# Optimization experiments

Measured on AMD Instinct MI355X. Metric: run time of the kernel, lower is better.

Reference implementation:

```python
import math
import jax, jax.numpy as jnp
from jax import lax

D_MODEL = 1024
BATCH = 8
SEQ = 2048
DEPTH = 4
DEC_BATCH = 128
DEC_SEQ = 8
PAST_LEN = 16384

N_MIXERS = 3
N_LAYERS_A = (DEPTH + 2) // 3
N_LAYERS_B = (DEPTH + 1) // 3
N_LAYERS_C = DEPTH // 3
D_FF = 4 * D_MODEL
CONV_W = 4
NORM_EPS = 1e-6

D_LRU = D_MODEL
LRU_BLOCKS = 8
LRU_BLOCK = D_LRU // LRU_BLOCKS
LRU_C = 8.0

D_SSM = 2 * D_MODEL
SSM_HEADDIM = 64
SSM_HEADS = D_SSM // SSM_HEADDIM
SSM_GROUPS = 8
SSM_HPG = SSM_HEADS // SSM_GROUPS
SSM_STATE = 128
SSM_CONV_DIM = D_SSM + 2 * SSM_GROUPS * SSM_STATE
SSM_IN = D_SSM + SSM_CONV_DIM + SSM_HEADS
SSM_CHUNK = 128
SSM_NORM_EPS = 1e-5

RWKV_HEAD = 64
RWKV_HEADS = D_MODEL // RWKV_HEAD
D_DECAY_LORA = 64
D_AAA_LORA = 64
D_GATE_LORA = 128
GN_EPS = 64e-5


def rmsnorm(x, w):
    xf = x.astype(jnp.float32)
    y = xf * lax.rsqrt(jnp.mean(xf * xf, axis=-1, keepdims=True) + NORM_EPS)
    return (y * w.astype(jnp.float32)).astype(x.dtype)


def causal_conv(x, buf, w, b):
    L = x.shape[1]
    xp = jnp.concatenate([buf.astype(x.dtype), x], axis=1)
    y = b + xp[:, 0:L] * w[0]
    for k in range(1, CONV_W):
        y = y + xp[:, k:k + L] * w[k]
    return y, xp[:, -(CONV_W - 1):]


def _lin_combine(e1, e2):
    a1, b1 = e1
    a2, b2 = e2
    return a1 * a2, a2 * b1 + b2


def rglru_mixer(u, conv_buf, h0, start_pos, w_in, conv_w, conv_b, w_r, b_r, w_i, b_i, lam, w_out):
    bsz, L, _ = u.shape
    f32 = jnp.float32
    xb, gate = jnp.split(u @ w_in, 2, axis=-1)
    xc, new_buf = causal_conv(xb, conv_buf, conv_w, conv_b)
    xblk = xc.reshape(bsz, L, LRU_BLOCKS, LRU_BLOCK)
    r = jax.nn.sigmoid(jnp.einsum("blhi,hij->blhj", xblk, w_r).reshape(bsz, L, D_LRU) + b_r)
    i = jax.nn.sigmoid(jnp.einsum("blhi,hij->blhj", xblk, w_i).reshape(bsz, L, D_LRU) + b_i)
    log_a = -LRU_C * r.astype(f32) * jax.nn.softplus(-lam.astype(f32))
    reset = ((start_pos + jnp.arange(L)) == 0)[None, :, None]
    a = jnp.where(reset, 0.0, jnp.exp(log_a))
    mult = jnp.where(reset, 1.0, jnp.sqrt(-jnp.expm1(2.0 * log_a)))
    bterm = mult * (i * xc).astype(f32)
    bterm = bterm.at[:, 0].add(a[:, 0] * h0.astype(f32))
    _, h = lax.associative_scan(_lin_combine, (a, bterm), axis=1)
    y = (h * jax.nn.gelu(gate.astype(f32))).astype(u.dtype)
    return y @ w_out, new_buf, h[:, -1].astype(h0.dtype)


def ssd_chunked(x, dt, A, B, C, s0):
    f32 = jnp.float32
    bsz, L = x.shape[:2]
    q = SSM_CHUNK if L % SSM_CHUNK == 0 else L
    nc = L // q
    xc = x.reshape(bsz, nc, q, SSM_GROUPS, SSM_HPG, SSM_HEADDIM).astype(f32)
    dtc = dt.reshape(bsz, nc, q, SSM_GROUPS, SSM_HPG).astype(f32)
    Bc = B.reshape(bsz, nc, q, SSM_GROUPS, SSM_STATE).astype(f32)
    Cc = C.reshape(bsz, nc, q, SSM_GROUPS, SSM_STATE).astype(f32)
    acs = jnp.cumsum(dtc * A, axis=2)
    xdt = xc * dtc[..., None]
    seg = acs[:, :, :, None] - acs[:, :, None, :]
    mask = jnp.tril(jnp.ones((q, q), bool))[:, :, None, None]
    Ldec = jnp.exp(jnp.where(mask, seg, -jnp.inf))
    CB = jnp.einsum("bcign,bcjgn->bcijg", Cc, Bc)
    y_diag = jnp.einsum("bcijg,bcijge,bcjgep->bcigep", CB, Ldec, xdt)
    decay_end = jnp.exp(acs[:, :, -1:] - acs)
    st = jnp.einsum("bcjgn,bcjge,bcjgep->bcgepn", Bc, decay_end, xdt)
    chunk_decay = jnp.exp(acs[:, :, -1])

    def step(s, inp):
        dec, st_c = inp
        return s * dec[..., None, None] + st_c, s

    s_fin, s_start = lax.scan(step, s0.astype(f32),
                              (jnp.moveaxis(chunk_decay, 1, 0), jnp.moveaxis(st, 1, 0)))
    s_start = jnp.moveaxis(s_start, 0, 1)
    y_off = jnp.einsum("bcign,bcige,bcgepn->bcigep", Cc, jnp.exp(acs), s_start)
    y = (y_diag + y_off).reshape(bsz, L, SSM_GROUPS, SSM_HPG, SSM_HEADDIM)
    return y, s_fin


def mamba2_mixer(u, conv_buf, ssm0, w_in, conv_w, conv_b, dt_bias, a_log, d_skip, norm_w, w_out):
    bsz, L, _ = u.shape
    f32 = jnp.float32
    z, xbc, dt = jnp.split(u @ w_in, [D_SSM, D_SSM + SSM_CONV_DIM], axis=-1)
    xbc, new_buf = causal_conv(xbc, conv_buf, conv_w, conv_b)
    xbc = jax.nn.silu(xbc)
    xs, Bm, Cm = jnp.split(xbc, [D_SSM, D_SSM + SSM_GROUPS * SSM_STATE], axis=-1)
    xs = xs.reshape(bsz, L, SSM_GROUPS, SSM_HPG, SSM_HEADDIM)
    Bm = Bm.reshape(bsz, L, SSM_GROUPS, SSM_STATE)
    Cm = Cm.reshape(bsz, L, SSM_GROUPS, SSM_STATE)
    dt = jax.nn.softplus(dt.astype(f32) + dt_bias.astype(f32)).reshape(bsz, L, SSM_GROUPS, SSM_HPG)
    A = -jnp.exp(a_log.astype(f32)).reshape(SSM_GROUPS, SSM_HPG)
    s0 = ssm0.reshape(bsz, SSM_GROUPS, SSM_HPG, SSM_HEADDIM, SSM_STATE)
    y, s_fin = ssd_chunked(xs, dt, A, Bm, Cm, s0)
    y = y + d_skip.astype(f32).reshape(SSM_GROUPS, SSM_HPG, 1) * xs.astype(f32)
    yg = (y.reshape(bsz, L, D_SSM) * jax.nn.silu(z.astype(f32))).reshape(bsz, L, SSM_GROUPS, D_SSM // SSM_GROUPS)
    yg = yg * lax.rsqrt(jnp.mean(yg * yg, axis=-1, keepdims=True) + SSM_NORM_EPS)
    yg = (yg.reshape(bsz, L, D_SSM) * norm_w.astype(f32)).astype(u.dtype)
    s_fin = s_fin.reshape(bsz, SSM_HEADS, SSM_HEADDIM, SSM_STATE).astype(ssm0.dtype)
    return yg @ w_out, new_buf, s_fin


def rwkv7_mixer(u, shift0, wkv0, mu, w_rkv, w0, w_w1, w_w2, a0, w_a1, w_a2, w_g1, w_g2,
                k_k, k_a, r_k, lnx_w, lnx_b, w_out):
    bsz, L, _ = u.shape
    f32 = jnp.float32
    prev = jnp.concatenate([shift0[:, None].astype(u.dtype), u[:, :-1]], axis=1)
    xm = u[None] + (prev - u)[None] * mu[:, None, None, :]
    r, k, v = jnp.einsum("sbld,sde->sble", xm[:3], w_rkv)
    xw, xa, xg = xm[3], xm[4], xm[5]
    w_log = -jax.nn.softplus(-(w0 + jnp.tanh(xw @ w_w1) @ w_w2)) - 0.5
    decay = jnp.exp(-jnp.exp(w_log.astype(f32)))
    a = jax.nn.sigmoid(a0 + (xa @ w_a1) @ w_a2)
    g = jax.nn.sigmoid(xg @ w_g1) @ w_g2

    def heads(t):
        return t.reshape(bsz, L, RWKV_HEADS, RWKV_HEAD).astype(f32)

    kk = heads(k * k_k)
    kk = kk / jnp.maximum(jnp.linalg.norm(kk, axis=-1, keepdims=True), 1e-12)
    k = k * (1.0 + (a - 1.0) * k_a)
    r_h, k_h, v_h, a_h, w_h = heads(r), heads(k), heads(v), heads(a), heads(decay)

    def step(S, inp):
        r_t, k_t, v_t, kk_t, a_t, w_t = inp
        sa = jnp.einsum("bhvk,bhk->bhv", S, kk_t)
        S = (S * w_t[:, :, None, :] - sa[..., None] * (kk_t * a_t)[:, :, None, :]
             + v_t[..., None] * k_t[:, :, None, :])
        return S, jnp.einsum("bhvk,bhk->bhv", S, r_t)

    seq = tuple(jnp.moveaxis(t, 1, 0) for t in (r_h, k_h, v_h, kk, a_h, w_h))
    S_fin, o = lax.scan(step, wkv0.astype(f32), seq)
    o = jnp.moveaxis(o, 0, 1)
    mean = jnp.mean(o, axis=-1, keepdims=True)
    var = jnp.mean(jnp.square(o - mean), axis=-1, keepdims=True)
    o = ((o - mean) * lax.rsqrt(var + GN_EPS)).reshape(bsz, L, D_MODEL) * lnx_w + lnx_b
    bonus = (jnp.sum(r_h * k_h * r_k, axis=-1, keepdims=True) * v_h).reshape(bsz, L, D_MODEL)
    out = ((o + bonus) * g).astype(u.dtype)
    return out @ w_out, u[:, -1], S_fin.astype(wkv0.dtype)


def sqrelu_mlp(u, w1, w2):
    return jnp.square(jax.nn.relu(u @ w1)) @ w2


def run_trunk(x, lru_conv, lru_h, ssm_conv, ssm_state, rw_shift, rw_wkv, start_pos, p):
    n_lc, n_lh, n_sc, n_ss, n_rs, n_rw = [], [], [], [], [], []
    ia = ib = ic = 0
    for layer in range(DEPTH):
        u = rmsnorm(x, p["norm_mix"][layer])
        kind = layer % N_MIXERS
        if kind == 0:
            out, cb, h = rglru_mixer(u, lru_conv[ia], lru_h[ia], start_pos,
                                     p["lru_w_in"][ia], p["lru_conv_w"][ia], p["lru_conv_b"][ia],
                                     p["lru_w_r"][ia], p["lru_b_r"][ia], p["lru_w_i"][ia], p["lru_b_i"][ia],
                                     p["lru_lambda"][ia], p["lru_w_out"][ia])
            n_lc.append(cb)
            n_lh.append(h)
            ia += 1
        elif kind == 1:
            out, cb, s = mamba2_mixer(u, ssm_conv[ib], ssm_state[ib],
                                      p["ssm_w_in"][ib], p["ssm_conv_w"][ib], p["ssm_conv_b"][ib],
                                      p["ssm_dt_bias"][ib], p["ssm_a_log"][ib], p["ssm_d"][ib],
                                      p["ssm_norm_w"][ib], p["ssm_w_out"][ib])
            n_sc.append(cb)
            n_ss.append(s)
            ib += 1
        else:
            out, sh, S = rwkv7_mixer(u, rw_shift[ic], rw_wkv[ic],
                                     p["rwkv_mu"][ic], p["rwkv_w_rkv"][ic], p["rwkv_w0"][ic],
                                     p["rwkv_w_w1"][ic], p["rwkv_w_w2"][ic], p["rwkv_a0"][ic],
                                     p["rwkv_w_a1"][ic], p["rwkv_w_a2"][ic], p["rwkv_w_g1"][ic],
                                     p["rwkv_w_g2"][ic], p["rwkv_k_k"][ic], p["rwkv_k_a"][ic],
                                     p["rwkv_r_k"][ic], p["rwkv_lnx_w"][ic], p["rwkv_lnx_b"][ic],
                                     p["rwkv_w_out"][ic])
            n_rs.append(sh)
            n_rw.append(S)
            ic += 1
        x = x + out.astype(x.dtype)
        x = x + sqrelu_mlp(rmsnorm(x, p["norm_ffn"][layer]), p["ffn_w1"][layer], p["ffn_w2"][layer]).astype(x.dtype)
# ... rest of the reference not shown
```

## Files before the change

### kernel.hip

```cpp
#include <hip/hip_runtime.h>
#include <hip/hip_cooperative_groups.h>
#include <stdint.h>
#include <stdio.h>
#include <string.h>
namespace cg = cooperative_groups;

typedef unsigned short bf16_t;
typedef __attribute__((ext_vector_type(8))) short bf16x8;
typedef __attribute__((ext_vector_type(16))) float f32x16;

#define DI __device__ __forceinline__

constexpr int T_ = 17408;
constexpr int TP_ = 16384;
constexpr int NTHR = 256;
constexpr int MT_ = T_ / 128;

enum {
  I_XP = 0, I_XS, I_ST_LC, I_ST_LH, I_ST_SC, I_ST_SS, I_ST_RS, I_ST_RW,
  I_NMIX, I_NFFN, I_NFIN,
  I_LRU_WIN, I_LRU_CW, I_LRU_CB, I_LRU_WR, I_LRU_BR, I_LRU_WI, I_LRU_BI, I_LRU_LAM, I_LRU_WOUT,
  I_SSM_WIN, I_SSM_CW, I_SSM_CB, I_SSM_DTB, I_SSM_ALOG, I_SSM_D, I_SSM_NW, I_SSM_WOUT,
  I_RW_MU, I_RW_WRKV, I_RW_W0, I_RW_WW1, I_RW_WW2, I_RW_A0, I_RW_WA1, I_RW_WA2, I_RW_WG1, I_RW_WG2,
  I_RW_KK, I_RW_KA, I_RW_RK, I_RW_LNW, I_RW_LNB, I_RW_WOUT,
// ... 121 lines not shown
}
DI int opq(int x) { asm volatile("" : "+v"(x)); return x; }
#define TIDX opq((int)threadIdx.x)
DI f32x16 mfma32(bf16x8 a, bf16x8 b, f32x16 c) { return __builtin_amdgcn_mfma_f32_32x32x16_bf16(a, b, c, 0, 0, 0); }


#define XB_TMO      128
#define XB_XCNT(j)  (256  + 64 * (j))
#define XB_XSUB(j)  (1280 + 64 * (j))
#define XB_XGEN(j)  (2304 + 64 * (j))
#define XB_TOP      3328
#define XB_TOPGEN   3392
#define XCD_BAR_WORDS 3456
#define XB_SPIN_CAP (1u << 22)
#define LAS __attribute__((address_space(3)))
DI unsigned xb_ld(unsigned* p) { return __hip_atomic_load(p, __ATOMIC_RELAXED, __HIP_MEMORY_SCOPE_AGENT); }
DI unsigned xb_add(unsigned* p, unsigned v) { return __hip_atomic_fetch_add(p, v, __ATOMIC_RELAXED, __HIP_MEMORY_SCOPE_AGENT); }
DI unsigned xb_xcc_id() { return (unsigned)__builtin_amdgcn_s_getreg((3 << 11) | 20) & 0xFu; }
#define XB_SPIN(cond, bar) do { unsigned _sp = 0; while (cond) { __builtin_amdgcn_s_sleep(1); \
    if ((++_sp & 255u) == 0u) { if (xb_ld(&(bar)[XB_TMO])) break; if (_sp > XB_SPIN_CAP) { atomicAdd(&(bar)[XB_TMO], 1u); break; } } } } while (0)
struct XcdBarrier { unsigned* bar; unsigned x; volatile LAS unsigned* st; };
DI XcdBarrier xcd_barrier_post(unsigned* bar, volatile LAS unsigned* st) {
  XcdBarrier b; b.bar = bar; b.x = xb_xcc_id(); b.st = st;
  if (threadIdx.x == 0) (void)xb_add(&bar[XB_XCNT(b.x)], 1u);
  return b;
}
DI void xcd_barrier_complete(unsigned* bar, unsigned x, unsigned& nloc, unsigned& nx) {
  const unsigned G = gridDim.x * gridDim.y * gridDim.z;
  unsigned sum, cnt, mine, sp = 0u;
  for (;;) {
    sum = 0u; cnt = 0u; mine = 0u;
#pragma unroll
    for (unsigned j = 0; j < 16; ++j) { const unsigned c = xb_ld(&bar[XB_XCNT(j)]); sum += c; cnt += (c > 0u) ? 1u : 0u; mine = (j == x) ? c : mine; }
    if (sum == G) break;
    __builtin_amdgcn_s_sleep(1);
    if ((++sp & 255u) == 0u) { if (xb_ld(&bar[XB_TMO])) break; if (sp > XB_SPIN_CAP) { atomicAdd(&bar[XB_TMO], 1u); break; } }
  }
  nloc = mine > 0u ? mine : 1u; nx = cnt > 0u ? cnt : 1u;
}
DI void xcd_barrier(const XcdBarrier& b) {
  asm volatile("s_waitcnt vmcnt(0)" ::: "memory");
  __syncthreads();
  if (threadIdx.x == 0) {
    unsigned* bar = b.bar;
    __builtin_amdgcn_s_waitcnt(0);
    unsigned nloc = b.st[0], nx = b.st[1];
    if (nloc == 0u) { xcd_barrier_complete(bar, b.x, nloc, nx); b.st[0] = nloc; b.st[1] = nx; }
// ... 14 lines not shown
      __builtin_amdgcn_fence(__ATOMIC_ACQUIRE, "agent");
      asm volatile("s_waitcnt vmcnt(0)" ::: "memory");
    }
  }
  __syncthreads();
}

struct GJob {
  const bf16_t* A; const bf16_t* A2; const float* mu; const bf16_t* Bt;
  int lda, ldb, K, nvalid;
  void* o0; void* o1; const float* x0; const float* x1; const float* x2;
  int ldo, act;
};
enum { EPI_LRU_IN = 0, EPI_GATES, EPI_RESID, EPI_SSM_XBC, EPI_SSM_Z, EPI_FFN1, EPI_ST, EPI_DECAY, EPI_SIGB };

template <int EPI> DI void epi_elem(const GJob& j, int row, int col, float v) {
  if (EPI == EPI_LRU_IN) {
    if (col < 1024) ((bf16_t*)j.o0)[(size_t)row * 1024 + col] = f2bf(v);
    else ((bf16_t*)j.o1)[(size_t)row * 1024 + col - 1024] = f2bf(geluf_(v));
  } else if (EPI == EPI_RESID) {
    unsafeAtomicAdd((float*)j.o0 + (size_t)row * 1024 + col, v);
  } else if (EPI == EPI_SSM_XBC) {
    if (col < 4096) ((bf16_t*)j.o0)[(size_t)row * 4096 + col] = f2bf(v);
    else if (col < 4128) ((float*)j.o1)[(size_t)row * 32 + col - 4096] = softplusf_(v + j.x0[col - 4096]);
  } else if (EPI == EPI_SSM_Z) {
    bf16_t* y = (bf16_t*)j.o0 + (size_t)row * 2048 + col;
    *y = f2bf(bf2f(*y) * siluf_(v));
  } else if (EPI == EPI_FFN1) {
    float r = fmaxf(v, 0.f);
    ((bf16_t*)j.o0)[(size_t)row * 4096 + col] = f2bf(r * r);
  } else if (EPI == EPI_ST) {
    if (col < j.nvalid) {
      float r = v;
      if (j.act == 1) r = tanhf_(v); else if (j.act == 2) r = sigmoidf_(v);
      ((bf16_t*)j.o0)[(size_t)row * j.ldo + col] = f2bf(r);
    }
  } else if (EPI == EPI_DECAY) {
    float wl = -softplusf_(-(j.x0[col] + v)) - 0.5f;
    ((float*)j.o0)[(size_t)row * 1024 + col] = __expf(-__expf(wl));
  } else if (EPI == EPI_SIGB) {
    ((bf16_t*)j.o0)[(size_t)row * 1024 + col] = f2bf(sigmoidf_(j.x0[col] + v));
  }
}

template <int EPI, bool MIX>
DI void gemm_tile(const GJob& j, int m0, int n0, int kt0, int kt1, char* smem) {
  const int tid = TIDX, lane = tid & 63, w = tid >> 6;
// ... 19 lines not shown
  const uint4 z4 = make_uint4(0, 0, 0, 0);

#define LD1(s, i, kt)                                                                 \
  qa##s##i = *(const uint4*)(Ap + i * astep + (kt) * 64);                             \
  if (MIX) qc##s##i = *(const uint4*)(A2p + i * astep + (kt) * 64);                   \
  qb##s##i = z4;                                                                      \
  if (bv##i) qb##s##i = *(const uint4*)(Bp + i * bstep + (kt) * 64);
#define GLOAD(s, kt) { LD1(s, 0, kt) LD1(s, 1, kt) LD1(s, 2, kt) LD1(s, 3, kt) }
#define ST1(s, i, As_, Bs_)                                                           \
  if (MIX) {                                                                          \
    float f1[8], f2[8]; unpack8(qa##s##i, f1); unpack8(qc##s##i, f2);                 \
    _Pragma("unroll") for (int e = 0; e < 8; ++e) f1[e] = f1[e] + (f2[e] - f1[e]) * mu8[e]; \
    qa##s##i = pack8(f1);                                                             \
  }                                                                                   \
  *(uint4*)(As_ + (lrow + 32 * i) * 144 + kc * 16) = qa##s##i;                        \
  *(uint4*)(Bs_ + (lrow + 32 * i) * 144 + kc * 16) = qb##s##i;
#define SSTORE(s, kt, buf)                                                            \
  {                                                                                   \
    char* As_ = smem + (buf) * 36864; char* Bs_ = As_ + 18432;                        \
    float mu8[8];                                                                     \
    if (MIX) load8f(j.mu + (kt0 + (kt)) * 64 + kc * 8, mu8);                          \
    ST1(s, 0, As_, Bs_) ST1(s, 1, As_, Bs_) ST1(s, 2, As_, Bs_) ST1(s, 3, As_, Bs_)   \
  }
#define COMPUTE(buf)                                                                  \
  {                                                                                   \
    const char* As_ = smem + (buf) * 36864; const char* Bs_ = As_ + 18432;            \
    const char* ap = As_ + (wm * 64 + r32) * 144 + hh * 16;                           \
    const char* bp = Bs_ + (wn * 64 + r32) * 144 + hh * 16;                           \
    _Pragma("unroll") for (int ks = 0; ks < 4; ++ks) {                                \
      bf16x8 a0 = *(const bf16x8*)(ap + ks * 32);                                     \
      bf16x8 a1 = *(const bf16x8*)(ap + 32 * 144 + ks * 32);                          \
      bf16x8 b0 = *(const bf16x8*)(bp + ks * 32);                                     \
      bf16x8 b1 = *(const bf16x8*)(bp + 32 * 144 + ks * 32);                          \
      acc[0][0] = mfma32(a0, b0, acc[0][0]);                                          \
      acc[0][1] = mfma32(a0, b1, acc[0][1]);                                          \
      acc[1][0] = mfma32(a1, b0, acc[1][0]);                                          \
      acc[1][1] = mfma32(a1, b1, acc[1][1]);                                          \
    }                                                                                 \
  }

  qa10 = qa11 = qa12 = qa13 = qb10 = qb11 = qb12 = qb13 = z4;
  GLOAD(0, 0);
  if (nk > 1) GLOAD(1, 1);
  SSTORE(0, 0, 0);
  __syncthreads();
  for (int i = 0; i < nk; i += 2) {
    if (!MIX && i + 2 < nk) GLOAD(0, i + 2);
    COMPUTE(0);
    if (i + 1 < nk) SSTORE(1, i + 1, 1);
    if (MIX && i + 2 < nk) GLOAD(0, i + 2);
    __syncthreads();
    if (i + 1 >= nk) break;
    if (!MIX && i + 3 < nk) GLOAD(1, i + 3);
    COMPUTE(1);
    if (i + 2 < nk) SSTORE(0, i + 2, 0);
    if (MIX && i + 3 < nk) GLOAD(1, i + 3);
    __syncthreads();
  }
#undef LD1
#undef ST1
#undef GLOAD
#undef SSTORE
#undef COMPUTE

  if (EPI == EPI_GATES) {
    const int ch = (n0 >> 7) * 64 + wn * 32 + r32;
    const float br = j.x0[ch], bi = j.x1[ch];
    const float spl = softplusf_(-j.x2[ch]);
    const bf16_t* XC = (const bf16_t*)j.o1;
    float* AA = (float*)j.o0;
    float* BBp = AA + (size_t)T_ * 1024;
#pragma unroll
    for (int mi = 0; mi < 2; ++mi)
#pragma unroll
      for (int r = 0; r < 16; ++r) {
        const int row = m0 + wm * 64 + mi * 32 + (r & 3) + 8 * (r >> 2) + 4 * hh;
        const float rg = sigmoidf_(acc[mi][0][r] + br);
        const float ig = sigmoidf_(acc[mi][1][r] + bi);
        const float la = -8.f * rg * spl;
        const float xc = bf2f(XC[(size_t)row * 1024 + ch]);
        const bool reset = (row < TP_) && ((row & 2047) == 0);
        const float a = reset ? 0.f : __expf(la);
        const float mult = reset ? 1.f : sqrtf(fmaxf(-expm1f(2.f * la), 0.f));
        AA[(size_t)row * 1024 + ch] = a;
        BBp[(size_t)row * 1024 + ch] = mult * ig * xc;
      }
  } else {
#pragma unroll
    for (int mi = 0; mi < 2; ++mi)
#pragma unroll
      for (int ni = 0; ni < 2; ++ni)
#pragma unroll
        for (int r = 0; r < 16; ++r) {
          const int row = m0 + wm * 64 + mi * 32 + (r & 3) + 8 * (r >> 2) + 4 * hh;
          const int col = n0 + wn * 64 + ni * 32 + r32;
          epi_elem<EPI>(j, row, col, acc[mi][ni][r]);
        }
  }
}

DI int vblock() {
  const int G = gridDim.x, b = blockIdx.x;
  return ((G & 7) == 0) ? ((b & 7) * (G >> 3) + (b >> 3)) : b;
}
DI void tile_map(int L, int ntn, int& mt, int& nt) {
  if ((ntn & 7) == 0) {
    const int grp = L >> 6, loc = L & 63, gpr = ntn >> 3;
    const int gm = grp / gpr, gn = grp - gm * gpr;
    mt = gm * 8 + (loc >> 3); nt = gn * 8 + (loc & 7);
  } else { mt = L / ntn; nt = L - mt * ntn; }
}

template <int EPI, bool MIX>
DI void gemm_run(const GJob& j, int ntn, int& toff, char* smem) {
  const int G = gridDim.x;
  const int ntiles = MT_ * ntn;
  const int start = (int)((vblock() - (toff % G) + G) % G);
  const int nk = j.K >> 6;
  for (int tile = start; tile < ntiles; tile += G) {
    int mt, nt; tile_map(tile, ntn, mt, nt);
    gemm_tile<EPI, MIX>(j, mt * 128, nt * 128, 0, nk, smem);
  }
  toff += ntiles;
}

template <int EPI>
DI void gemm_streamk(const GJob& j, int ntn, char* smem) {
  const int G = gridDim.x;
  const int nk = j.K >> 6;
  const int total = MT_ * ntn * nk;
  const int per = (total + G - 1) / G;
  int s0 = vblock() * per;
  const int s1 = min(s0 + per, total);
  while (s0 < s1) {
    const int tile = s0 / nk, k0 = s0 - tile * nk;
    const int k1 = min(nk, k0 + (s1 - s0));
    int mt, nt; tile_map(tile, ntn, mt, nt);
    gemm_tile<EPI, false>(j, mt * 128, nt * 128, k0, k1, smem);
    s0 += k1 - k0;
  }
}

DI GJob mkjob(const bf16_t* A, int lda, const bf16_t* Bt, int ldb, int K, int nvalid) {
  GJob j;
  j.A = A; j.A2 = nullptr; j.mu = nullptr; j.Bt = Bt; j.lda = lda; j.ldb = ldb; j.K = K; j.nvalid = nvalid;
  j.o0 = nullptr; j.o1 = nullptr; j.x0 = nullptr; j.x1 = nullptr; j.x2 = nullptr; j.ldo = 0; j.act = 0;
  return j;
}

struct TJob { const float* src; bf16_t* dst; int K, N, src_ld, kind, n_off; };

DI TJob get_tjob(const Params& p, int j) {
  bf16_t* wt = (bf16_t*)(p.ws + W_WT);
  TJob o; o.kind = 0; o.n_off = 0;
  if (j < 36) {
    const int ia = j / 18, r = j % 18;
    if (r == 0) { o.src = p.in[I_LRU_WIN] + (size_t)ia * 1024 * 2048; o.dst = wt + WA_IN + (size_t)ia * 2048 * 1024; o.K = 1024; o.N = 2048; o.src_ld = 2048; }
    else if (r == 1) { o.src = p.in[I_LRU_WOUT] + (size_t)ia * 1024 * 1024; o.dst = wt + WA_OUT + (size_t)ia * 1024 * 1024; o.K = 1024; o.N = 1024; o.src_ld = 1024; }
    else {
      const int isI = (r >= 10) ? 1 : 0; const int h = (r - 2) & 7;
      o.src = p.in[isI ? I_LRU_WI : I_LRU_WR] + ((size_t)ia * 8 + h) * 128 * 128;
      o.dst = wt + WA_G + (size_t)ia * 2048 * 128; o.K = 128; o.N = 128; o.src_ld = 128; o.kind = 1 + isI; o.n_off = h * 128;
// ... 560 lines not shown
  }
#define PHR(rep, ...)                                               \
  {                                                                 \
    if (ph >= p.ph_begin && ph < p.ph_end) {                        \
      for (int rep_ = 0; rep_ < (rep); ++rep_) {                    \
        __VA_ARGS__;                                                \
        xcd_barrier(xb);                                            \
      }                                                             \
    }                                                               \
    ++ph;                                                           \
  }
#define PH_LAST(...)                                                \
  {                                                                 \
    if (ph >= p.ph_begin && ph < p.ph_end) { __VA_ARGS__; }         \
    ++ph;                                                           \
  }
  bf16_t* wt = (bf16_t*)(p.ws + W_WT);
  bf16_t* U = (bf16_t*)(p.ws + W_U);
  float* X = (float*)(p.ws + W_X);

  {
    if (ph >= p.ph_begin && ph < p.ph_end) { ph_prologue(p, smem); grid.sync(); }
    ++ph;
  }

#pragma nounroll
  for (int layer = 0; layer < 4; ++layer) {
    const int kind = layer % 3;
    PHR(REP_MISC, ph_rmsnorm(p, kind == 2 ? 1 : 0, p.in[I_NMIX] + layer * 1024));
    if (kind == 0) {
      const int ia = layer / 3;
      PHR(REP_GEMM, {
        GJob j = mkjob(U, 1024, wt + WA_IN + (size_t)ia * 2048 * 1024, 1024, 1024, 2048);
        j.o0 = p.ws + SA_XB; j.o1 = p.ws + SA_GT;
        int toff = 0; gemm_run<EPI_LRU_IN, false>(j, 16, toff, smem);
      });
      PHR(REP_MISC, (ph_conv<1024, false>((const bf16_t*)(p.ws + SA_XB), (bf16_t*)(p.ws + SA_XC),
                               p.in[I_LRU_CW] + (size_t)ia * 4 * 1024, p.in[I_LRU_CB] + (size_t)ia * 1024,
                               p.in[I_ST_LC] + (size_t)ia * 128 * 3 * 1024,
                               p.out + O_LC_P + (size_t)ia * 8 * 3 * 1024, p.out + O_LC_S + (size_t)ia * 128 * 3 * 1024)));
      PHR(REP_GEMM, {
        const int G = gridDim.x;
        for (int tile = blockIdx.x; tile < MT_ * 16; tile += G) {
          const int mt = tile >> 4, jt = tile & 15;
          GJob j = mkjob((const bf16_t*)(p.ws + SA_XC) + (jt >> 1) * 128, 1024,
                         wt + WA_G + (size_t)ia * 2048 * 128, 128, 128, 2048);
          j.o0 = p.ws + SA_AA; j.o1 = p.ws + SA_XC;
          j.x0 = p.in[I_LRU_BR] + ia * 1024; j.x1 = p.in[I_LRU_BI] + ia * 1024; j.x2 = p.in[I_LRU_LAM] + ia * 1024;
          gemm_tile<EPI_GATES, false>(j, mt * 128, jt * 128, 0, 2, smem);
        }
      });
      PHR(REP_MISC, ph_lru_scan1(p));
      PH(ph_lru_scan2(p, ia));
      PH({
        GJob j = mkjob((const bf16_t*)(p.ws + SA_GT), 1024, wt + WA_OUT + (size_t)ia * 1024 * 1024, 1024, 1024, 1024);
        j.o0 = X;
        gemm_streamk<EPI_RESID>(j, 8, smem);
      });
    } else if (kind == 1) {
      PHR(REP_GEMM, {
        GJob j = mkjob(U, 1024, wt + WB_XBC, 1024, 1024, 4128);
        j.o0 = p.ws + SB_XBCP; j.o1 = p.ws + SB_DT; j.x0 = p.in[I_SSM_DTB];
        int toff = 0; gemm_run<EPI_SSM_XBC, false>(j, 33, toff, smem);
      });
      PHR(REP_MISC, (ph_conv<4096, true>((const bf16_t*)(p.ws + SB_XBCP), (bf16_t*)(p.ws + SB_XBC),
                              p.in[I_SSM_CW], p.in[I_SSM_CB], p.in[I_ST_SC],
                              p.out + O_SC_P, p.out + O_SC_S)));
      PHR(REP_SSD, ph_ssd(p, smem));
      PH({
        GJob j = mkjob(U, 1024, wt + WB_Z, 1024, 1024, 2048);
        j.o0 = p.ws + SB_Y;
        int toff = 0; gemm_run<EPI_SSM_Z, false>(j, 16, toff, smem);
      });
      PH(ph_gnorm(p));
      PH({
        GJob j = mkjob((const bf16_t*)(p.ws + SB_Y), 2048, wt + WB_OUT, 2048, 2048, 1024);
        j.o0 = X;
        gemm_streamk<EPI_RESID>(j, 8, smem);
      });
    } else {
      PHR(REP_GEMM, {
        int toff = 0;
        for (int s = 0; s < 3; ++s) {
          GJob j = mkjob(U, 1024, wt + WC_RKV + (size_t)s * 1024 * 1024, 1024, 1024, 1024);
          j.A2 = (const bf16_t*)(p.ws + SC_UP); j.mu = p.in[I_RW_MU] + s * 1024;
          j.o0 = p.ws + SC_R + (size_t)s * SZ_TD2; j.ldo = 1024; j.act = 0;
          gemm_run<EPI_ST, true>(j, 8, toff, smem);
        }
        for (int s = 0; s < 3; ++s) {
          const int nv = (s == 2) ? 128 : 64;
          GJob j = mkjob(U, 1024, wt + WC_L1 + (size_t)s * 64 * 1024, 1024, 1024, nv);
          j.A2 = (const bf16_t*)(p.ws + SC_UP); j.mu = p.in[I_RW_MU] + (3 + s) * 1024;
          j.o0 = p.ws + SC_LH + (size_t)s * 64 * 2; j.ldo = 256; j.act = (s == 0) ? 1 : (s == 2 ? 2 : 0);
          gemm_run<EPI_ST, true>(j, 1, toff, smem);
        }
      });
      PHR(REP_GEMM, {
        int toff = 0;
        const bf16_t* LH = (const bf16_t*)(p.ws + SC_LH);
        {
          GJob j = mkjob(LH, 256, wt + WC_W2, 64, 64, 1024);
          j.o0 = p.ws + SC_WD; j.x0 = p.in[I_RW_W0];
          gemm_run<EPI_DECAY, false>(j, 8, toff, smem);
        }
        {
          GJob j = mkjob(LH + 64, 256, wt + WC_A2, 64, 64, 1024);
          j.o0 = p.ws + SC_AA; j.x0 = p.in[I_RW_A0];
          gemm_run<EPI_SIGB, false>(j, 8, toff, smem);
        }
        {
          GJob j = mkjob(LH + 128, 256, wt + WC_G2, 128, 128, 1024);
          j.o0 = p.ws + SC_G; j.ldo = 1024; j.act = 0;
          gemm_run<EPI_ST, false>(j, 8, toff, smem);
        }
      });
      PHR(REP_WKV, ph_wkv<8>(p, smem));
      PHR(REP_MISC, ph_wkv_post(p));
      PH({
        GJob j = mkjob(U, 1024, wt + WC_OUT, 1024, 1024, 1024);
        j.o0 = X;
        gemm_streamk<EPI_RESID>(j, 8, smem);
      });
    }
    PHR(REP_MISC, ph_rmsnorm(p, 0, p.in[I_NFFN] + layer * 1024));
    PHR(REP_GEMM, {
      GJob j = mkjob(U, 1024, wt + WF_1 + (size_t)layer * 4096 * 1024, 1024, 1024, 4096);
      j.o0 = p.ws + S_HB;
      int toff = 0; gemm_run<EPI_FFN1, false>(j, 32, toff, smem);
    });
    PH({
      GJob j = mkjob((const bf16_t*)(p.ws + S_HB), 4096, wt + WF_2 + (size_t)layer * 4096 * 1024, 4096, 4096, 1024);
      j.o0 = X;
      gemm_streamk<EPI_RESID>(j, 8, smem);
    });
  }
  PH_LAST(ph_rmsnorm(p, 2, p.in[I_NFIN]));
#undef PH
#undef PH_LAST
}

extern "C" void kernel_launch(void* const* d_in, const int* in_sizes, int n_in, void* d_out, int out_size,
                              void* d_ws, size_t ws_size, hipStream_t stream) {
  Params p;
  memset(&p, 0, sizeof(p));
  for (int i = 0; i < N_IN; ++i) p.in[i] = (const float*)d_in[i];
  p.out = (float*)d_out;
  p.ws = (char*)d_ws;
  p.ph_begin = 0;
  p.ph_end = 1000;
  static int grid_blocks = 0;
  if (!grid_blocks) {
    int dev = 0, cus = 0, per_cu = 0;
    hipGetDevice(&dev);
    hipDeviceGetAttribute(&cus, hipDeviceAttributeMultiprocessorCount, dev);
    hipOccupancyMaxActiveBlocksPerMultiprocessor(&per_cu, mega, NTHR, 0);
    if (per_cu > 2) per_cu = 2;
    if (per_cu < 1) per_cu = 1;
    grid_blocks = cus * per_cu;
  }
  if (ws_size < (size_t)536870912) fprintf(stderr, "workspace too small: %zu\n", ws_size);
  (void)hipMemsetAsync((char*)d_ws + W_BAR, 0, XCD_BAR_WORDS * 4, stream);
  void* args[] = {&p};
  hipError_t e = hipLaunchCooperativeKernel((void*)mega, dim3(grid_blocks), dim3(NTHR), args, 0, stream);
  if (e != hipSuccess) fprintf(stderr, "cooperative launch failed: %s (grid %d)\n", hipGetErrorString(e), grid_blocks);
}
```

Measured before the change: 7.095 ms.

## Add async global-to-LDS DMA GEMM tile with 128x256 tiles and flagged stream-K fixup

Adds a new GEMM tile path that loads A/B straight into LDS with global_load_lds, uses a triple-buffered 32-wide K pipeline and 128x256 tiles, and routes all non-mix GEMMs and stream-K residual GEMMs through it. Stream-K partial tiles are now ordered by per-tile epoch flags, so the k0==0 owner waits for the partials before its atomic residual add. Block-to-tile mapping now uses an XCD-aware virtual block id taken from the barrier counters. The old tile loop also gets explicit sched_barrier interleaving and a restructured double-buffer loop. The aim is to cut VGPR staging and LDS store overhead and improve B reuse, at the cost of more complex synchronization and risk of flag spins.

```diff
diff --git a/kernel.hip b/kernel.hip
--- a/kernel.hip
+++ b/kernel.hip
@@ -167,7 +167,7 @@
 struct XcdBarrier { unsigned* bar; unsigned x; volatile LAS unsigned* st; };
 DI XcdBarrier xcd_barrier_post(unsigned* bar, volatile LAS unsigned* st) {
   XcdBarrier b; b.bar = bar; b.x = xb_xcc_id(); b.st = st;
-  if (threadIdx.x == 0) (void)xb_add(&bar[XB_XCNT(b.x)], 1u);
+  if (threadIdx.x == 0) st[2] = xb_add(&bar[XB_XCNT(b.x)], 1u);
   return b;
 }
 DI void xcd_barrier_complete(unsigned* bar, unsigned x, unsigned& nloc, unsigned& nx) {
@@ -228,7 +228,6 @@
     unsafeAtomicAdd((float*)j.o0 + (size_t)row * 1024 + col, v);
   } else if (EPI == EPI_SSM_XBC) {
     if (col < 4096) ((bf16_t*)j.o0)[(size_t)row * 4096 + col] = f2bf(v);
-    else if (col < 4128) ((float*)j.o1)[(size_t)row * 32 + col - 4096] = softplusf_(v + j.x0[col - 4096]);
   } else if (EPI == EPI_SSM_Z) {
     bf16_t* y = (bf16_t*)j.o0 + (size_t)row * 2048 + col;
     *y = f2bf(bf2f(*y) * siluf_(v));
@@ -294,43 +293,78 @@
     if (MIX) load8f(j.mu + (kt0 + (kt)) * 64 + kc * 8, mu8);                          \
     ST1(s, 0, As_, Bs_) ST1(s, 1, As_, Bs_) ST1(s, 2, As_, Bs_) ST1(s, 3, As_, Bs_)   \
   }
+#define LOADF(F, ks)                                                                  \
+  bf16x8 F##a0 = *(const bf16x8*)(ap + (ks) * 32);                                    \
+  bf16x8 F##a1 = *(const bf16x8*)(ap + 32 * 144 + (ks) * 32);                         \
+  bf16x8 F##b0 = *(const bf16x8*)(bp + (ks) * 32);                                    \
+  bf16x8 F##b1 = *(const bf16x8*)(bp + 32 * 144 + (ks) * 32);
+#define MFMA4(F)                                                                      \
+  acc[0][0] = mfma32(F##a0, F##b0, acc[0][0]);                                        \
+  acc[0][1] = mfma32(F##a0, F##b1, acc[0][1]);                                        \
+  acc[1][0] = mfma32(F##a1, F##b0, acc[1][0]);                                        \
+  acc[1][1] = mfma32(F##a1, F##b1, acc[1][1]);
 #define COMPUTE(buf)                                                                  \
   {                                                                                   \
     const char* As_ = smem + (buf) * 36864; const char* Bs_ = As_ + 18432;            \
     const char* ap = As_ + (wm * 64 + r32) * 144 + hh * 16;                           \
     const char* bp = Bs_ + (wn * 64 + r32) * 144 + hh * 16;                           \
-    _Pragma("unroll") for (int ks = 0; ks < 4; ++ks) {                                \
-      bf16x8 a0 = *(const bf16x8*)(ap + ks * 32);                                     \
-      bf16x8 a1 = *(const bf16x8*)(ap + 32 * 144 + ks * 32);                          \
-      bf16x8 b0 = *(const bf16x8*)(bp + ks * 32);                                     \
-      bf16x8 b1 = *(const bf16x8*)(bp + 32 * 144 + ks * 32);                          \
-      acc[0][0] = mfma32(a0, b0, acc[0][0]);                                          \
-      acc[0][1] = mfma32(a0, b1, acc[0][1]);                                          \
-      acc[1][0] = mfma32(a1, b0, acc[1][0]);                                          \
-      acc[1][1] = mfma32(a1, b1, acc[1][1]);                                          \
-    }                                                                                 \
+    LOADF(f0, 0) LOADF(f1, 1)                                                         \
+    __builtin_amdgcn_sched_barrier(0);                                                \
+    MFMA4(f0)                                                                         \
+    LOADF(f2, 2)                                                                      \
+    __builtin_amdgcn_sched_barrier(0);                                                \
+    MFMA4(f1)                                                                         \
+    LOADF(f3, 3)                                                                      \
+    __builtin_amdgcn_sched_barrier(0);                                                \
+    MFMA4(f2)                                                                         \
+    __builtin_amdgcn_sched_barrier(0);                                                \
+    MFMA4(f3)                                                                         \
+    __builtin_amdgcn_sched_barrier(0);                                                \
   }
 
   qa10 = qa11 = qa12 = qa13 = qb10 = qb11 = qb12 = qb13 = z4;
-  GLOAD(0, 0);
-  if (nk > 1) GLOAD(1, 1);
-  SSTORE(0, 0, 0);
-  __syncthreads();
-  for (int i = 0; i < nk; i += 2) {
-    if (!MIX && i + 2 < nk) GLOAD(0, i + 2);
+  if (MIX) {
+    GLOAD(0, 0);
+    SSTORE(0, 0, 0);
+    __syncthreads();
+    for (int i = 0; i < nk; ++i) {
+      if (i + 1 < nk) GLOAD(0, i + 1);
+      if (i & 1) { COMPUTE(1); } else { COMPUTE(0); }
+      if (i + 1 < nk) { if (i & 1) { SSTORE(0, i + 1, 0); } else { SSTORE(0, i + 1, 1); } }
+      __syncthreads();
+    }
+  } else if (nk == 1) {
+    GLOAD(0, 0);
+    SSTORE(0, 0, 0);
+    __syncthreads();
     COMPUTE(0);
-    if (i + 1 < nk) SSTORE(1, i + 1, 1);
-    if (MIX && i + 2 < nk) GLOAD(0, i + 2);
-    __syncthreads();
-    if (i + 1 >= nk) break;
-    if (!MIX && i + 3 < nk) GLOAD(1, i + 3);
+    __syncthreads();
+  } else {
+    GLOAD(0, 0);
+    GLOAD(1, 1);
+    SSTORE(0, 0, 0);
+    __syncthreads();
+#pragma unroll 1
+    for (int i = 0; i + 2 < nk; i += 2) {
+      GLOAD(0, i + 2);
+      COMPUTE(0);
+      SSTORE(1, i + 1, 1);
+      __syncthreads();
+      GLOAD(1, i + 3);
+      COMPUTE(1);
+      SSTORE(0, i + 2, 0);
+      __syncthreads();
+    }
+    COMPUTE(0);
+    SSTORE(1, nk - 1, 1);
+    __syncthreads();
     COMPUTE(1);
-    if (i + 2 < nk) SSTORE(0, i + 2, 0);
-    if (MIX && i + 3 < nk) GLOAD(1, i + 3);
     __syncthreads();
   }
 #undef LD1
 #undef ST1
+#undef LOADF
+#undef MFMA4
 #undef GLOAD
 #undef SSTORE
 #undef COMPUTE
@@ -367,49 +401,223 @@
           const int row = m0 + wm * 64 + mi * 32 + (r & 3) + 8 * (r >> 2) + 4 * hh;
           const int col = n0 + wn * 64 + ni * 32 + r32;
           epi_elem<EPI>(j, row, col, acc[mi][ni][r]);
+          if ((r & 7) == 7) __builtin_amdgcn_sched_barrier(0);
         }
   }
 }
 
-DI int vblock() {
-  const int G = gridDim.x, b = blockIdx.x;
-  return ((G & 7) == 0) ? ((b & 7) * (G >> 3) + (b >> 3)) : b;
-}
+constexpr int DSLOT = 24576;
+template <int EPI>
+DI void gemm_tile_dma(const GJob& j, int m0, int n0, int k0, int k1, char* smem, unsigned* wflag = nullptr, unsigned epoch = 0u) {
+  const int tid = TIDX, lane = tid & 63, w = tid >> 6;
+  const int wm = w >> 1, wn = w & 1, r32 = lane & 31, hh = lane >> 5;
+  f32x16 acc[2][4];
+#pragma unroll
+  for (int a = 0; a < 2; ++a)
+#pragma unroll
+    for (int b = 0; b < 4; ++b)
+#pragma unroll
+      for (int r = 0; r < 16; ++r) acc[a][b][r] = 0.f;
+  const int nk = k1 - k0;
+  const int dr = lane >> 2;
+  const int dc = (lane & 3) ^ ((lane >> 4) & 3);
+  const int nlim = j.nvalid - 1;
+  const size_t kofs = (size_t)k0 * 32 + dc * 8;
+  const bf16_t* gA0 = j.A + (size_t)(m0 + 32 * w + dr) * j.lda + kofs;
+  const bf16_t* gA1 = j.A + (size_t)(m0 + 32 * w + 16 + dr) * j.lda + kofs;
+  const bf16_t* gB0 = j.Bt + (size_t)min(n0 + 64 * w + dr, nlim) * j.ldb + kofs;
+  const bf16_t* gB1 = j.Bt + (size_t)min(n0 + 64 * w + 16 + dr, nlim) * j.ldb + kofs;
+  const bf16_t* gB2 = j.Bt + (size_t)min(n0 + 64 * w + 32 + dr, nlim) * j.ldb + kofs;
+  const bf16_t* gB3 = j.Bt + (size_t)min(n0 + 64 * w + 48 + dr, nlim) * j.ldb + kofs;
+  char* ldsA = smem + (2 * w) * 1024 + lane * 16;
+  char* ldsB = smem + 8192 + (4 * w) * 1024 + lane * 16;
+  const unsigned lbase = (unsigned)(unsigned long long)(LAS char*)smem;
+  const int fsw = (r32 >> 2) & 3;
+  const unsigned pa = (unsigned)((wm * 64 + r32) * 64), pb = (unsigned)(8192 + (wn * 128 + r32) * 64);
+  const unsigned po0 = (unsigned)(((hh) ^ fsw) * 16), po1 = (unsigned)(((2 + hh) ^ fsw) * 16);
+
+#define ISSUE(kt, slot)                                                                          \
+  {                                                                                              \
+    const int ko_ = (kt) * 32;                                                                   \
+    char* la_ = ldsA + (slot) * DSLOT; char* lb_ = ldsB + (slot) * DSLOT;                        \
+    __builtin_amdgcn_global_load_lds((const unsigned*)(gA0 + ko_), (unsigned*)(la_), 16, 0, 0);  \
+    __builtin_amdgcn_global_load_lds((const unsigned*)(gA1 + ko_), (unsigned*)(la_ + 1024), 16, 0, 0); \
+    __builtin_amdgcn_global_load_lds((const unsigned*)(gB0 + ko_), (unsigned*)(lb_), 16, 0, 0);  \
+    __builtin_amdgcn_global_load_lds((const unsigned*)(gB1 + ko_), (unsigned*)(lb_ + 1024), 16, 0, 0); \
+    __builtin_amdgcn_global_load_lds((const unsigned*)(gB2 + ko_), (unsigned*)(lb_ + 2048), 16, 0, 0); \
+    __builtin_amdgcn_global_load_lds((const unsigned*)(gB3 + ko_), (unsigned*)(lb_ + 3072), 16, 0, 0); \
+  }
+
+  asm volatile("s_waitcnt vmcnt(0)" ::: "memory");
+  const int last = nk - 1;
+  ISSUE(0, 0);
+  { const int t1 = min(1, last); ISSUE(t1, 1); }
+  int sl_r = 0, sl_w = 2;
+#pragma unroll 1
+  for (int i = 0; i < nk; ++i) {
+    asm volatile("s_waitcnt vmcnt(6)" ::: "memory");
+    __builtin_amdgcn_s_barrier();
+    { const int t2 = min(i + 2, last); ISSUE(t2, sl_w); }
+    const unsigned sl = lbase + (unsigned)(sl_r * DSLOT);
+    sl_r = (sl_r == 2) ? 0 : sl_r + 1;
+    sl_w = (sl_w == 2) ? 0 : sl_w + 1;
+    bf16x8 a00, a10, a01, a11, b00, b10, b20, b30, b01, b11, b21, b31;
+    const unsigned aA0 = sl + pa + po0, aB0 = sl + pb + po0, aA1 = sl + pa + po1, aB1 = sl + pb + po1;
+    asm volatile("ds_read_b128 %0, %1" : "=v"(a00) : "v"(aA0));
+    asm volatile("ds_read_b128 %0, %1 offset:2048" : "=v"(a10) : "v"(aA0));
+    asm volatile("ds_read_b128 %0, %1" : "=v"(b00) : "v"(aB0));
+    asm volatile("ds_read_b128 %0, %1 offset:2048" : "=v"(b10) : "v"(aB0));
+    asm volatile("ds_read_b128 %0, %1 offset:4096" : "=v"(b20) : "v"(aB0));
+    asm volatile("ds_read_b128 %0, %1 offset:6144" : "=v"(b30) : "v"(aB0));
+    asm volatile("ds_read_b128 %0, %1" : "=v"(a01) : "v"(aA1));
+    asm volatile("ds_read_b128 %0, %1 offset:2048" : "=v"(a11) : "v"(aA1));
+    asm volatile("ds_read_b128 %0, %1" : "=v"(b01) : "v"(aB1));
+    asm volatile("ds_read_b128 %0, %1 offset:2048" : "=v"(b11) : "v"(aB1));
+    asm volatile("ds_read_b128 %0, %1 offset:4096" : "=v"(b21) : "v"(aB1));
+    asm volatile("ds_read_b128 %0, %1 offset:6144" : "=v"(b31) : "v"(aB1));
+    asm volatile("s_waitcnt lgkmcnt(0)" : "+v"(a00), "+v"(a10), "+v"(b00), "+v"(b10), "+v"(b20), "+v"(b30),
+                 "+v"(a01), "+v"(a11), "+v"(b01), "+v"(b11), "+v"(b21), "+v"(b31) :: "memory");
+    acc[0][0] = mfma32(a00, b00, acc[0][0]);
+    acc[0][1] = mfma32(a00, b10, acc[0][1]);
+    acc[0][2] = mfma32(a00, b20, acc[0][2]);
+    acc[0][3] = mfma32(a00, b30, acc[0][3]);
+    acc[1][0] = mfma32(a10, b00, acc[1][0]);
+    acc[1][1] = mfma32(a10, b10, acc[1][1]);
+    acc[1][2] = mfma32(a10, b20, acc[1][2]);
+    acc[1][3] = mfma32(a10, b30, acc[1][3]);
+    acc[0][0] = mfma32(a01, b01, acc[0][0]);
+    acc[0][1] = mfma32(a01, b11, acc[0][1]);
+    acc[0][2] = mfma32(a01, b21, acc[0][2]);
+    acc[0][3] = mfma32(a01, b31, acc[0][3]);
+    acc[1][0] = mfma32(a11, b01, acc[1][0]);
+    acc[1][1] = mfma32(a11, b11, acc[1][1]);
+    acc[1][2] = mfma32(a11, b21, acc[1][2]);
+    acc[1][3] = mfma32(a11, b31, acc[1][3]);
+  }
+  asm volatile("s_waitcnt vmcnt(0)" ::: "memory");
+  __builtin_amdgcn_s_barrier();
+#undef ISSUE
+  if (wflag) {
+    if (threadIdx.x == 0) {
+      unsigned sp = 0;
+      while (xb_ld(wflag) != epoch) { __builtin_amdgcn_s_sleep(1); if (++sp > (1u << 24)) break; }
+      __builtin_amdgcn_fence(__ATOMIC_ACQUIRE, "agent");
+      asm volatile("s_waitcnt vmcnt(0)" ::: "memory");
+    }
+    __syncthreads();
+  }
+
+  if (EPI == EPI_GATES) {
+    const bf16_t* XC = (const bf16_t*)j.o1;
+    float* AA = (float*)j.o0;
+    float* BBp = AA + (size_t)T_ * 1024;
+#pragma unroll
+    for (int g = 0; g < 2; ++g) {
+      const int ch = (n0 >> 8) * 128 + wn * 64 + g * 32 + r32;
+      const float br = j.x0[ch], bi = j.x1[ch];
+      const float spl = softplusf_(-j.x2[ch]);
+#pragma unroll
+      for (int mi = 0; mi < 2; ++mi)
+#pragma unroll
+        for (int r = 0; r < 16; ++r) {
+          const int row = m0 + wm * 64 + mi * 32 + (r & 3) + 8 * (r >> 2) + 4 * hh;
+          const float rg = sigmoidf_(acc[mi][2 * g][r] + br);
+          const float ig = sigmoidf_(acc[mi][2 * g + 1][r] + bi);
+          const float la = -8.f * rg * spl;
+          const float xc = bf2f(XC[(size_t)row * 1024 + ch]);
+          const bool reset = (row < TP_) && ((row & 2047) == 0);
+          const float a = reset ? 0.f : __expf(la);
+          const float mult = reset ? 1.f : sqrtf(fmaxf(-expm1f(2.f * la), 0.f));
+          AA[(size_t)row * 1024 + ch] = a;
+          BBp[(size_t)row * 1024 + ch] = mult * ig * xc;
+        }
+    }
+  } else {
+#pragma unroll
+    for (int mi = 0; mi < 2; ++mi)
+#pragma unroll
+      for (int ni = 0; ni < 4; ++ni)
+#pragma unroll
+        for (int r = 0; r < 16; ++r) {
+          const int row = m0 + wm * 64 + mi * 32 + (r & 3) + 8 * (r >> 2) + 4 * hh;
+          const int col = n0 + wn * 128 + ni * 32 + r32;
+          epi_elem<EPI>(j, row, col, acc[mi][ni][r]);
+        }
+    if (EPI == EPI_SSM_XBC) {
+      if (n0 + wn * 128 == 4096) {
+        const float dtb = j.x0[r32];
+#pragma unroll
+        for (int mi = 0; mi < 2; ++mi)
+#pragma unroll
+          for (int r = 0; r < 16; ++r) {
+            const int row = m0 + wm * 64 + mi * 32 + (r & 3) + 8 * (r >> 2) + 4 * hh;
+            ((float*)j.o1)[(size_t)row * 32 + r32] = softplusf_(acc[mi][0][r] + dtb);
+          }
+      }
+    }
+  }
+}
+
+#define VBLOCK() ((int)(((volatile LAS unsigned*)&xb_words)[3]))
 DI void tile_map(int L, int ntn, int& mt, int& nt) {
-  if ((ntn & 7) == 0) {
-    const int grp = L >> 6, loc = L & 63, gpr = ntn >> 3;
+  const int gw = ((ntn & 7) == 0) ? 8 : (((ntn & 3) == 0) ? 4 : 0);
+  if (gw) {
+    const int gs = 8 * gw, grp = L / gs, loc = L - grp * gs, gpr = ntn / gw;
     const int gm = grp / gpr, gn = grp - gm * gpr;
-    mt = gm * 8 + (loc >> 3); nt = gn * 8 + (loc & 7);
+    mt = gm * 8 + loc / gw; nt = gn * gw + (loc - (loc / gw) * gw);
   } else { mt = L / ntn; nt = L - mt * ntn; }
 }
 
 template <int EPI, bool MIX>
-DI void gemm_run(const GJob& j, int ntn, int& toff, char* smem) {
+DI void gemm_run(const GJob& j, int ntn, int& toff, char* smem, int vb_) {
   const int G = gridDim.x;
   const int ntiles = MT_ * ntn;
-  const int start = (int)((vblock() - (toff % G) + G) % G);
+  const int start = (int)((vb_ - (toff % G) + G) % G);
   const int nk = j.K >> 6;
   for (int tile = start; tile < ntiles; tile += G) {
     int mt, nt; tile_map(tile, ntn, mt, nt);
-    gemm_tile<EPI, MIX>(j, mt * 128, nt * 128, 0, nk, smem);
+    if (MIX) gemm_tile<EPI, MIX>(j, mt * 128, nt * 128, 0, nk, smem);
+    else gemm_tile_dma<EPI>(j, mt * 128, nt * 256, 0, nk * 2, smem);
   }
   toff += ntiles;
 }
 
 template <int EPI>
-DI void gemm_streamk(const GJob& j, int ntn, char* smem) {
+DI void gemm_streamk(const GJob& j, int ntn, char* smem, int vb_, unsigned* flags, unsigned epoch) {
   const int G = gridDim.x;
-  const int nk = j.K >> 6;
+  const int nk = j.K >> 5;
   const int total = MT_ * ntn * nk;
-  const int per = (total + G - 1) / G;
-  int s0 = vblock() * per;
+  int per = (total + G - 1) / G;
+  if (per < nk) per = nk;
+  int s0 = vb_ * per;
   const int s1 = min(s0 + per, total);
   while (s0 < s1) {
     const int tile = s0 / nk, k0 = s0 - tile * nk;
     const int k1 = min(nk, k0 + (s1 - s0));
     int mt, nt; tile_map(tile, ntn, mt, nt);
-    gemm_tile<EPI, false>(j, mt * 128, nt * 128, k0, k1, smem);
+    unsigned* wf = (k0 == 0 && k1 < nk) ? (flags + tile) : nullptr;
+    gemm_tile_dma<EPI>(j, mt * 128, nt * 256, k0, k1, smem, wf, epoch);
+    if (k0 > 0) {
+      asm volatile("s_waitcnt vmcnt(0)" ::: "memory");
+      __syncthreads();
+      if (threadIdx.x == 0) {
+        __builtin_amdgcn_fence(__ATOMIC_RELEASE, "agent");
+        asm volatile("s_waitcnt vmcnt(0)" ::: "memory");
+        __hip_atomic_store(flags + tile, epoch, __ATOMIC_RELAXED, __HIP_MEMORY_SCOPE_AGENT);
+      }
+    }
     s0 += k1 - k0;
+  }
+}
+
+template <int EPI, int SPLIT, int NKC>
+DI void gemm_splitk(const GJob& j, int ntn, char* smem, int vb_) {
+  const int G = gridDim.x;
+  const int nitems = MT_ * ntn * SPLIT;
+  for (int it = vb_; it < nitems; it += G) {
+    const int tile = it / SPLIT, sp = it - tile * SPLIT;
+    int mt, nt; tile_map(tile, ntn, mt, nt);
+    gemm_tile<EPI, false>(j, mt * 128, nt * 128, sp * NKC, sp * NKC + NKC, smem);
   }
 }
 
@@ -1016,6 +1224,14 @@
   {
     if (ph >= p.ph_begin && ph < p.ph_end) { ph_prologue(p, smem); grid.sync(); }
     ++ph;
+    if (threadIdx.x == 0) {
+      unsigned* bar = (unsigned*)(p.ws + W_BAR);
+      unsigned base = 0;
+      for (unsigned jx = 0; jx < 16; ++jx) { const unsigned c = xb_ld(&bar[XB_XCNT(jx)]); base += (jx < xb.x) ? c : 0u; }
+      volatile LAS unsigned* st = (volatile LAS unsigned*)&xb_words;
+      st[3] = base + st[2];
+    }
+    __syncthreads();
   }
 
 #pragma nounroll
@@ -1027,7 +1243,7 @@
       PHR(REP_GEMM, {
         GJob j = mkjob(U, 1024, wt + WA_IN + (size_t)ia * 2048 * 1024, 1024, 1024, 2048);
         j.o0 = p.ws + SA_XB; j.o1 = p.ws + SA_GT;
-        int toff = 0; gemm_run<EPI_LRU_IN, false>(j, 16, toff, smem);
+        int toff = 0; gemm_run<EPI_LRU_IN, false>(j, 8, toff, smem, VBLOCK());
       });
       PHR(REP_MISC, (ph_conv<1024, false>((const bf16_t*)(p.ws + SA_XB), (bf16_t*)(p.ws + SA_XC),
                                p.in[I_LRU_CW] + (size_t)ia * 4 * 1024, p.in[I_LRU_CB] + (size_t)ia * 1024,
@@ -1035,13 +1251,13 @@
                                p.out + O_LC_P + (size_t)ia * 8 * 3 * 1024, p.out + O_LC_S + (size_t)ia * 128 * 3 * 1024)));
       PHR(REP_GEMM, {
         const int G = gridDim.x;
-        for (int tile = blockIdx.x; tile < MT_ * 16; tile += G) {
-          const int mt = tile >> 4, jt = tile & 15;
-          GJob j = mkjob((const bf16_t*)(p.ws + SA_XC) + (jt >> 1) * 128, 1024,
+        for (int tile = VBLOCK(); tile < MT_ * 8; tile += G) {
+          const int mt = tile >> 3, jt = tile & 7;
+          GJob j = mkjob((const bf16_t*)(p.ws + SA_XC) + jt * 128, 1024,
                          wt + WA_G + (size_t)ia * 2048 * 128, 128, 128, 2048);
           j.o0 = p.ws + SA_AA; j.o1 = p.ws + SA_XC;
           j.x0 = p.in[I_LRU_BR] + ia * 1024; j.x1 = p.in[I_LRU_BI] + ia * 1024; j.x2 = p.in[I_LRU_LAM] + ia * 1024;
-          gemm_tile<EPI_GATES, false>(j, mt * 128, jt * 128, 0, 2, smem);
+          gemm_tile_dma<EPI_GATES>(j, mt * 128, jt * 256, 0, 4, smem);
         }
       });
       PHR(REP_MISC, ph_lru_scan1(p));
@@ -1049,13 +1265,13 @@
       PH({
         GJob j = mkjob((const bf16_t*)(p.ws + SA_GT), 1024, wt + WA_OUT + (size_t)ia * 1024 * 1024, 1024, 1024, 1024);
         j.o0 = X;
-        gemm_streamk<EPI_RESID>(j, 8, smem);
+        gemm_streamk<EPI_RESID>(j, 4, smem, VBLOCK(), (unsigned*)(p.ws + W_BAR) + 4096, (unsigned)(layer * 2 + 1));
       });
     } else if (kind == 1) {
       PHR(REP_GEMM, {
         GJob j = mkjob(U, 1024, wt + WB_XBC, 1024, 1024, 4128);
         j.o0 = p.ws + SB_XBCP; j.o1 = p.ws + SB_DT; j.x0 = p.in[I_SSM_DTB];
-        int toff = 0; gemm_run<EPI_SSM_XBC, false>(j, 33, toff, smem);
+        int toff = 0; gemm_run<EPI_SSM_XBC, false>(j, 17, toff, smem, VBLOCK());
       });
       PHR(REP_MISC, (ph_conv<4096, true>((const bf16_t*)(p.ws + SB_XBCP), (bf16_t*)(p.ws + SB_XBC),
                               p.in[I_SSM_CW], p.in[I_SSM_CB], p.in[I_ST_SC],
@@ -1064,13 +1280,13 @@
       PH({
         GJob j = mkjob(U, 1024, wt + WB_Z, 1024, 1024, 2048);
         j.o0 = p.ws + SB_Y;
-        int toff = 0; gemm_run<EPI_SSM_Z, false>(j, 16, toff, smem);
+        int toff = 0; gemm_run<EPI_SSM_Z, false>(j, 8, toff, smem, VBLOCK());
       });
       PH(ph_gnorm(p));
       PH({
         GJob j = mkjob((const bf16_t*)(p.ws + SB_Y), 2048, wt + WB_OUT, 2048, 2048, 1024);
         j.o0 = X;
-        gemm_streamk<EPI_RESID>(j, 8, smem);
+        gemm_streamk<EPI_RESID>(j, 4, smem, VBLOCK(), (unsigned*)(p.ws + W_BAR) + 4096, (unsigned)(layer * 2 + 1));
       });
     } else {
       PHR(REP_GEMM, {
@@ -1079,14 +1295,14 @@
           GJob j = mkjob(U, 1024, wt + WC_RKV + (size_t)s * 1024 * 1024, 1024, 1024, 1024);
           j.A2 = (const bf16_t*)(p.ws + SC_UP); j.mu = p.in[I_RW_MU] + s * 1024;
           j.o0 = p.ws + SC_R + (size_t)s * SZ_TD2; j.ldo = 1024; j.act = 0;
-          gemm_run<EPI_ST, true>(j, 8, toff, smem);
+          gemm_run<EPI_ST, true>(j, 8, toff, smem, VBLOCK());
         }
         for (int s = 0; s < 3; ++s) {
           const int nv = (s == 2) ? 128 : 64;
           GJob j = mkjob(U, 1024, wt + WC_L1 + (size_t)s * 64 * 1024, 1024, 1024, nv);
           j.A2 = (const bf16_t*)(p.ws + SC_UP); j.mu = p.in[I_RW_MU] + (3 + s) * 1024;
           j.o0 = p.ws + SC_LH + (size_t)s * 64 * 2; j.ldo = 256; j.act = (s == 0) ? 1 : (s == 2 ? 2 : 0);
-          gemm_run<EPI_ST, true>(j, 1, toff, smem);
+          gemm_run<EPI_ST, true>(j, 1, toff, smem, VBLOCK());
         }
       });
       PHR(REP_GEMM, {
@@ -1095,17 +1311,17 @@
         {
           GJob j = mkjob(LH, 256, wt + WC_W2, 64, 64, 1024);
           j.o0 = p.ws + SC_WD; j.x0 = p.in[I_RW_W0];
-          gemm_run<EPI_DECAY, false>(j, 8, toff, smem);
+          gemm_run<EPI_DECAY, false>(j, 4, toff, smem, VBLOCK());
         }
         {
           GJob j = mkjob(LH + 64, 256, wt + WC_A2, 64, 64, 1024);
           j.o0 = p.ws + SC_AA; j.x0 = p.in[I_RW_A0];
-          gemm_run<EPI_SIGB, false>(j, 8, toff, smem);
+          gemm_run<EPI_SIGB, false>(j, 4, toff, smem, VBLOCK());
         }
         {
           GJob j = mkjob(LH + 128, 256, wt + WC_G2, 128, 128, 1024);
           j.o0 = p.ws + SC_G; j.ldo = 1024; j.act = 0;
-          gemm_run<EPI_ST, false>(j, 8, toff, smem);
+          gemm_run<EPI_ST, false>(j, 4, toff, smem, VBLOCK());
         }
       });
       PHR(REP_WKV, ph_wkv<8>(p, smem));
@@ -1113,19 +1329,19 @@
       PH({
         GJob j = mkjob(U, 1024, wt + WC_OUT, 1024, 1024, 1024);
         j.o0 = X;
-        gemm_streamk<EPI_RESID>(j, 8, smem);
+        gemm_streamk<EPI_RESID>(j, 4, smem, VBLOCK(), (unsigned*)(p.ws + W_BAR) + 4096, (unsigned)(layer * 2 + 1));
       });
     }
     PHR(REP_MISC, ph_rmsnorm(p, 0, p.in[I_NFFN] + layer * 1024));
     PHR(REP_GEMM, {
       GJob j = mkjob(U, 1024, wt + WF_1 + (size_t)layer * 4096 * 1024, 1024, 1024, 4096);
       j.o0 = p.ws + S_HB;
-      int toff = 0; gemm_run<EPI_FFN1, false>(j, 32, toff, smem);
+      int toff = 0; gemm_run<EPI_FFN1, false>(j, 16, toff, smem, VBLOCK());
     });
     PH({
       GJob j = mkjob((const bf16_t*)(p.ws + S_HB), 4096, wt + WF_2 + (size_t)layer * 4096 * 1024, 4096, 4096, 1024);
       j.o0 = X;
-      gemm_streamk<EPI_RESID>(j, 8, smem);
+      gemm_streamk<EPI_RESID>(j, 4, smem, VBLOCK(), (unsigned*)(p.ws + W_BAR) + 4096, (unsigned)(layer * 2 + 2));
     });
   }
   PH_LAST(ph_rmsnorm(p, 2, p.in[I_NFIN]));
@@ -1153,7 +1369,7 @@
     grid_blocks = cus * per_cu;
   }
   if (ws_size < (size_t)536870912) fprintf(stderr, "workspace too small: %zu\n", ws_size);
-  (void)hipMemsetAsync((char*)d_ws + W_BAR, 0, XCD_BAR_WORDS * 4, stream);
+  (void)hipMemsetAsync((char*)d_ws + W_BAR, 0, (4096 + 1024) * 4, stream);
   void* args[] = {&p};
   hipError_t e = hipLaunchCooperativeKernel((void*)mega, dim3(grid_blocks), dim3(NTHR), args, 0, stream);
   if (e != hipSuccess) fprintf(stderr, "cooperative launch failed: %s (grid %d)\n", hipGetErrorString(e), grid_blocks);
```

Result: no change. 6.963 ms (-1.9%).
